# Kernel tuning notes

Hardware: AMD Instinct MI355X
Metric: run time of the kernel (lower is better)

## Reference

```python
import math
import jax, jax.numpy as jnp
from jax import lax

D_MODEL = 1024
BATCH = 8
SEQ = 2048
DEPTH = 2
DEC_BATCH = 128
DEC_SEQ = 1

W_A = D_MODEL
N_BLOCKS_A = 8
BLK_A = W_A // N_BLOCKS_A
CONV_A = 4
LRU_C = 8.0
W_B = D_MODEL // 2
CONV_B = 31
W_C = D_MODEL // 2
GS_C = 16
G_C = W_C // GS_C
P_C = 64
N_BRANCH = 3
IN_W = W_A + 2 * W_B + W_C + N_BRANCH * D_MODEL
D_FF = int(math.ceil(8 * D_MODEL / 3 / 256) * 256)
EPS = 1e-6


def rms_norm(x, g):
    xf = x.astype(jnp.float32)
    y = xf * lax.rsqrt(jnp.mean(xf * xf, axis=-1, keepdims=True) + EPS)
    return (y * g.astype(jnp.float32)).astype(x.dtype)


def layer_norm(x, g, b):
    xf = x.astype(jnp.float32)
    mu = jnp.mean(xf, axis=-1, keepdims=True)
    xc = xf - mu
    y = xc * lax.rsqrt(jnp.mean(xc * xc, axis=-1, keepdims=True) + EPS)
    return (y * g.astype(jnp.float32) + b.astype(jnp.float32)).astype(x.dtype)


def causal_dwconv(u, buf, w, b):
    k = w.shape[0]
    full = jnp.concatenate([buf.astype(u.dtype), u], axis=1)
    y = lax.conv_general_dilated(full, w[:, None, :].astype(u.dtype), window_strides=(1,), padding='VALID',
                                 dimension_numbers=('NWC', 'WIO', 'NWC'), feature_group_count=u.shape[-1])
    return y + b.astype(u.dtype), full[:, -(k - 1):]


def _lin_combine(e1, e2):
    a1, b1 = e1
    a2, b2 = e2
    return a1 * a2, a2 * b1 + b2


def _cplx_combine(e1, e2):
    a1r, a1i, b1r, b1i = e1
    a2r, a2i, b2r, b2i = e2
    return (a2r * a1r - a2i * a1i, a2r * a1i + a2i * a1r,
            a2r * b1r - a2i * b1i + b2r, a2r * b1i + a2i * b1r + b2i)


def rg_lru(u, h0, w_rg, b_rg, w_ig, b_ig, lam_a):
    n, t, w = u.shape
    ub = u.reshape(n, t, N_BLOCKS_A, BLK_A)
    r = jax.nn.sigmoid(jnp.einsum('nthi,hij->nthj', ub, w_rg).reshape(n, t, w).astype(jnp.float32) + b_rg.astype(jnp.float32))
    ig = jax.nn.sigmoid(jnp.einsum('nthi,hij->nthj', ub, w_ig).reshape(n, t, w).astype(jnp.float32) + b_ig.astype(jnp.float32))
    log_a = -LRU_C * r * jax.nn.softplus(-lam_a.astype(jnp.float32))
    a = jnp.exp(log_a)
    bx = jnp.sqrt(-jnp.expm1(2.0 * log_a)) * ig * u.astype(jnp.float32)
    bx = bx.at[:, 0].add(a[:, 0] * h0.astype(jnp.float32))
    _, h = lax.associative_scan(_lin_combine, (a, bx), axis=1)
    return h.astype(u.dtype), h[:, -1]


def s5_ssm(u, s0_re, s0_im, lam_re, lam_im, log_dt, b_re, b_im, c_re, c_im, d_skip):
    n, t, w = u.shape
    uf = u.astype(jnp.float32)
    ug = uf.reshape(n, t, G_C, GS_C)
    dt = jnp.exp(log_dt.astype(jnp.float32))[:, None]
    lr, li = lam_re.astype(jnp.float32), lam_im.astype(jnp.float32)
    mag = jnp.exp(lr * dt)
    ar, ai = mag * jnp.cos(li * dt), mag * jnp.sin(li * dt)
    den = lr * lr + li * li
    qr = ((ar - 1.0) * lr + ai * li) / den
    qi = (ai * lr - (ar - 1.0) * li) / den
    br, bi = b_re.astype(jnp.float32), b_im.astype(jnp.float32)
    bbr = qr[..., None] * br - qi[..., None] * bi
    bbi = qr[..., None] * bi + qi[..., None] * br
    xr = jnp.einsum('ntgc,gpc->ntgp', ug, bbr)
    xi = jnp.einsum('ntgc,gpc->ntgp', ug, bbi)
    s0r, s0i = s0_re.astype(jnp.float32), s0_im.astype(jnp.float32)
    xr = xr.at[:, 0].add(ar * s0r - ai * s0i)
    xi = xi.at[:, 0].add(ar * s0i + ai * s0r)
    arb = jnp.broadcast_to(ar, xr.shape)
    aib = jnp.broadcast_to(ai, xi.shape)
    _, _, sr, si = lax.associative_scan(_cplx_combine, (arb, aib, xr, xi), axis=1)
    y = (jnp.einsum('ntgp,gcp->ntgc', sr, c_re.astype(jnp.float32))
         - jnp.einsum('ntgp,gcp->ntgc', si, c_im.astype(jnp.float32))).reshape(n, t, w)
    y = y + d_skip.astype(jnp.float32) * uf
    return y.astype(u.dtype), sr[:, -1], si[:, -1]


def layer(x, conv_a, h_a, conv_b, s_re, s_im,
          g_mix, w_in, w_conv_a, b_conv_a, w_rg, b_rg, w_ig, b_ig, lam_a,
          w_dw_b, b_dw_b, ln_g_b, ln_b_b,
          lam_re, lam_im, log_dt, b_ssm_re, b_ssm_im, c_ssm_re, c_ssm_im, d_ssm, w_glu_c, b_glu_c,
          b_gate, w_pa, w_pb, w_pc, w_out, g_ffn, w_ffn_in, w_ffn_out):
    h = rms_norm(x, g_mix)
    proj = jnp.einsum('ntd,de->nte', h, w_in)
    o1, o2, o3 = W_A, W_A + 2 * W_B, W_A + 2 * W_B + W_C
    u_a, z_b, u_c, gate_in = proj[..., :o1], proj[..., o1:o2], proj[..., o2:o3], proj[..., o3:]
    c_a, new_conv_a = causal_dwconv(u_a, conv_a, w_conv_a, b_conv_a)
    y_a, new_h = rg_lru(c_a, h_a, w_rg, b_rg, w_ig, b_ig, lam_a)
    glu_b = z_b[..., :W_B] * jax.nn.sigmoid(z_b[..., W_B:])
    c_b, new_conv_b = causal_dwconv(glu_b, conv_b, w_dw_b, b_dw_b)
    y_b = jax.nn.silu(layer_norm(c_b, ln_g_b, ln_b_b))
    y_c, new_s_re, new_s_im = s5_ssm(u_c, s_re, s_im, lam_re, lam_im, log_dt, b_ssm_re, b_ssm_im, c_ssm_re, c_ssm_im, d_ssm)
    y_c = jax.nn.gelu(y_c)
    y_c = y_c * jax.nn.sigmoid(jnp.einsum('ntc,ce->nte', y_c, w_glu_c) + b_glu_c)
    gates = jax.nn.sigmoid(gate_in + b_gate)
    g_a, g_b, g_c = gates[..., :D_MODEL], gates[..., D_MODEL:2 * D_MODEL], gates[..., 2 * D_MODEL:]
    merged = (g_a * jnp.einsum('ntc,cd->ntd', y_a, w_pa)
              + g_b * jnp.einsum('ntc,cd->ntd', y_b, w_pb)
              + g_c * jnp.einsum('ntc,cd->ntd', y_c, w_pc))
    x = x + jnp.einsum('ntd,de->nte', merged, w_out)
    h2 = rms_norm(x, g_ffn)
    gu = jnp.einsum('ntd,df->ntf', h2, w_ffn_in)
    x = x + jnp.einsum('ntf,fd->ntd', jax.nn.silu(gu[..., :D_FF]) * gu[..., D_FF:], w_ffn_out)
    return x, (new_conv_a, new_h.astype(x.dtype), new_conv_b, new_s_re.astype(x.dtype), new_s_im.astype(x.dtype))


def trunk(x, states, layer_params, g_final):
    outs = ([], [], [], [], [])
    for l in range(DEPTH):
        st = [s[l] for s in states]
        x, new = layer(x, *st, *[p[l] for p in layer_params])
        for o, v in zip(outs, new):
            o.append(v)
    stacked = [jnp.stack(o, axis=0) for o in outs]
    return rms_norm(x, g_final), stacked


def setup_inputs(seed: int = 0) -> dict:
    key = jax.random.key(seed)
    ks = iter(jax.random.split(key, 64))
    f32 = jnp.float32
    L = DEPTH

    def nrm(shape, s):
        return jax.random.normal(next(ks), shape, f32) * s

    u0 = jax.random.uniform(next(ks), (L, W_A), f32, minval=0.9, maxval=0.999)
    a_base = u0 ** (1.0 / LRU_C)
    lam_a = jnp.log(a_base) - jnp.log1p(-a_base)
    lam_im = jnp.broadcast_to(jnp.pi * jnp.arange(P_C, dtype=f32), (L, G_C, P_C)) + nrm((L, G_C, P_C), 0.01)
    log_dt = jax.random.uniform(next(ks), (L, G_C), f32, minval=math.log(0.001), maxval=math.log(0.1))
    return {
        'x_prompt': nrm((BATCH, SEQ, D_MODEL), 1.0),
        'x_sample': nrm((DEC_BATCH, DEC_SEQ, D_MODEL), 1.0),
        'state_lru_conv': nrm((L, DEC_BATCH, CONV_A - 1, W_A), 1.0),
        'state_lru_h': nrm((L, DEC_BATCH, W_A), 0.5),
        'state_cfm_conv': nrm((L, DEC_BATCH, CONV_B - 1, W_B), 1.0),
        'state_ssm_re': nrm((L, DEC_BATCH, G_C, P_C), 0.1),
        'state_ssm_im': nrm((L, DEC_BATCH, G_C, P_C), 0.1),
        'g_mix': 1.0 + nrm((L, D_MODEL), 0.02),
        'w_in': nrm((L, D_MODEL, IN_W), D_MODEL ** -0.5),
        'w_conv_a': nrm((L, CONV_A, W_A), CONV_A ** -0.5),
        'b_conv_a': nrm((L, W_A), 0.01),
        'w_rg': nrm((L, N_BLOCKS_A, BLK_A, BLK_A), BLK_A ** -0.5),
        'b_rg': nrm((L, W_A), 0.01),
        'w_ig': nrm((L, N_BLOCKS_A, BLK_A, BLK_A), BLK_A ** -0.5),
        'b_ig': nrm((L, W_A), 0.01),
        'lam_a': lam_a,
        'w_dw_b': nrm((L, CONV_B, W_B), CONV_B ** -0.5),
        'b_dw_b': nrm((L, W_B), 0.01),
        'ln_g_b': 1.0 + nrm((L, W_B), 0.02),
        'ln_b_b': nrm((L, W_B), 0.01),
        'lam_re': -0.5 + nrm((L, G_C, P_C), 0.01),
        'lam_im': lam_im,
        'log_dt': log_dt,
        'b_ssm_re': nrm((L, G_C, P_C, GS_C), (2.0 * GS_C) ** -0.5),
        'b_ssm_im': nrm((L, G_C, P_C, GS_C), (2.0 * GS_C) ** -0.5),
        'c_ssm_re': nrm((L, G_C, GS_C, P_C), P_C ** -0.5),
        'c_ssm_im': nrm((L, G_C, GS_C, P_C), P_C ** -0.5),
        'd_ssm': nrm((L, W_C), 1.0),
        'w_glu_c': nrm((L, W_C, W_C), W_C ** -0.5),
        'b_glu_c': nrm((L, W_C), 0.01),
        'b_gate': nrm((L, N_BRANCH * D_MODEL), 0.01),
        'w_pa': nrm((L, W_A, D_MODEL), W_A ** -0.5),
        'w_pb': nrm((L, W_B, D_MODEL), W_B ** -0.5),
        'w_pc': nrm((L, W_C, D_MODEL), W_C ** -0.5),
        'w_out': nrm((L, D_MODEL, D_MODEL), D_MODEL ** -0.5),
        'g_ffn': 1.0 + nrm((L, D_MODEL), 0.02),
        'w_ffn_in': nrm((L, D_MODEL, 2 * D_FF), D_MODEL ** -0.5),
        'w_ffn_out': nrm((L, D_FF, D_MODEL), D_FF ** -0.5),
        'g_final': 1.0 + nrm((D_MODEL,), 0.02),
    }


def reference(x_prompt, x_sample, state_lru_conv, state_lru_h, state_cfm_conv, state_ssm_re, state_ssm_im,
              g_mix, w_in, w_conv_a, b_conv_a, w_rg, b_rg, w_ig, b_ig, lam_a,
              w_dw_b, b_dw_b, ln_g_b, ln_b_b,
              lam_re, lam_im, log_dt, b_ssm_re, b_ssm_im, c_ssm_re, c_ssm_im, d_ssm, w_glu_c, b_glu_c,
              b_gate, w_pa, w_pb, w_pc, w_out, g_ffn, w_ffn_in, w_ffn_out, g_final):
    layer_params = (g_mix, w_in, w_conv_a, b_conv_a, w_rg, b_rg, w_ig, b_ig, lam_a,
                    w_dw_b, b_dw_b, ln_g_b, ln_b_b,
                    lam_re, lam_im, log_dt, b_ssm_re, b_ssm_im, c_ssm_re, c_ssm_im, d_ssm, w_glu_c, b_glu_c,
                    b_gate, w_pa, w_pb, w_pc, w_out, g_ffn, w_ffn_in, w_ffn_out)
    dt = x_prompt.dtype
    nb = x_prompt.shape[0]
    prompt_states = (jnp.zeros((DEPTH, nb, CONV_A - 1, W_A), dt),
                     jnp.zeros((DEPTH, nb, W_A), dt),
                     jnp.zeros((DEPTH, nb, CONV_B - 1, W_B), dt),
                     jnp.zeros((DEPTH, nb, G_C, P_C), dt),
                     jnp.zeros((DEPTH, nb, G_C, P_C), dt))
    y_prompt, p_new = trunk(x_prompt, prompt_states, layer_params, g_final)
    sample_states = (state_lru_conv, state_lru_h, state_cfm_conv, state_ssm_re, state_ssm_im)
    y_sample, s_new = trunk(x_sample, sample_states, layer_params, g_final)
    p_lru_conv, p_lru_h, p_cfm_conv, p_ssm_re, p_ssm_im = p_new
    s_lru_conv, s_lru_h, s_cfm_conv, s_ssm_re, s_ssm_im = s_new
    return (y_prompt, y_sample, p_lru_conv, p_lru_h, p_cfm_conv, p_ssm_re, p_ssm_im,
            s_lru_conv, s_lru_h, s_cfm_conv, s_ssm_re, s_ssm_im)
```

## Files before the change

kernel.hip:

```cpp
#include <hip/hip_runtime.h>
#include <hip/hip_cooperative_groups.h>
#include <cstdio>
namespace cg = cooperative_groups;

#define LAS __attribute__((address_space(3)))
typedef unsigned short bf16_t;
typedef short bf16x8 __attribute__((ext_vector_type(8)));
typedef float f32x4 __attribute__((ext_vector_type(4)));
typedef unsigned u32x4 __attribute__((ext_vector_type(4)));
typedef unsigned u32x2 __attribute__((ext_vector_type(2)));

constexpr int D = 1024, SEQ = 2048, NBATCH = 8, MP = 16384, MS = 128, MT = MP + MS;
constexpr int INW = 5632, DFF = 2816, WB = 512, NG = 32, NPC = 64, NLAYER = 2;
constexpr int NCHK = 1024;
constexpr int KS5 = 384;
constexpr float EPS = 1e-6f;

constexpr size_t O_PLC = 16908288, O_PLH = 16957440, O_PCC = 16973824, O_PSR = 17219584, O_PSI = 17252352,
                 O_SLC = 17285120, O_SLH = 18071552, O_SCC = 18333696, O_SSR = 22265856, O_SSI = 22790144;

constexpr size_t SZ34 = (size_t)MT * 1024 * 2, SZ17 = (size_t)MT * 512 * 2;
constexpr size_t OFF_WIN = 0;
constexpr size_t OFF_WGT = OFF_WIN + (size_t)5632 * 1024 * 2;
constexpr size_t OFF_WGLU = OFF_WGT + (size_t)2048 * 256 * 2;
// ... 20 lines not shown
constexpr size_t OFF_SF = OFF_YB + SZ17;
constexpr size_t SZG8 = (((size_t)MT * 3072) + 255) & ~(size_t)255;
constexpr size_t OFF_GT8 = OFF_SB;
constexpr int G8_SPLIT = 11008;
static_assert((size_t)G8_SPLIT * 3072 == SZ34 && (size_t)(MT - G8_SPLIT) * 3072 <= (size_t)32 * 1024 * KS5 * 2, "gate array placement");
constexpr size_t OFF_MRG = OFF_SC;
constexpr size_t OFF_BAR = OFF_SF + SZ17;
constexpr size_t WS_END = OFF_BAR + 16384;
static_assert((size_t)32 * 1024 * 128 * 4 <= SZ17, "ends fits");
static_assert((size_t)MT * 2816 * 2 <= 3 * SZ34, "act fits");
static_assert(WS_END <= (size_t)256 * 1024 * 1024, "workspace");

constexpr int LDS_BYTES = 128 * 1024 + 1024;

struct KArgs { const float* in[39]; float* out; unsigned char* ws; };
typedef const __attribute__((address_space(4))) KArgs* KArgsP;
__device__ __forceinline__ KArgsP kargs() { auto p = __builtin_amdgcn_kernarg_segment_ptr(); asm volatile("" : "+s"(p)); return (KArgsP)p; }

__device__ __forceinline__ unsigned cvt_pk_bf16(float lo, float hi) { unsigned r; asm volatile("v_cvt_pk_bf16_f32 %0, %1, %2" : "=v"(r) : "v"(lo), "v"(hi)); return r; }
__device__ __forceinline__ bf16_t f2bf(float f) { return (bf16_t)(cvt_pk_bf16(f, 0.f) & 0xffffu); }
__device__ __forceinline__ float bf2f(unsigned b) { return __uint_as_float(b << 16); }
__device__ __forceinline__ void store8(bf16_t* p, const float* v) { u32x4 w; w.x = cvt_pk_bf16(v[0], v[1]); w.y = cvt_pk_bf16(v[2], v[3]); w.z = cvt_pk_bf16(v[4], v[5]); w.w = cvt_pk_bf16(v[6], v[7]); *(u32x4*)p = w; }
__device__ __forceinline__ void store4(bf16_t* p, const f32x4 v) { u32x2 w; w.x = cvt_pk_bf16(v[0], v[1]); w.y = cvt_pk_bf16(v[2], v[3]); *(u32x2*)p = w; }
__device__ __forceinline__ void unpack8(const u32x4 w, float* v) {
    v[0] = __uint_as_float(w.x << 16); v[1] = __uint_as_float(w.x & 0xffff0000u); v[2] = __uint_as_float(w.y << 16); v[3] = __uint_as_float(w.y & 0xffff0000u);
    v[4] = __uint_as_float(w.z << 16); v[5] = __uint_as_float(w.z & 0xffff0000u); v[6] = __uint_as_float(w.w << 16); v[7] = __uint_as_float(w.w & 0xffff0000u); }
__device__ __forceinline__ void load8(const bf16_t* p, float* v) { unpack8(*(const u32x4*)p, v); }
__device__ __forceinline__ size_t g8row(int row) { return (size_t)row * 3072 + (row >= G8_SPLIT ? SZ34 : (size_t)0); }
__device__ __forceinline__ float sigm(float x) { return __builtin_amdgcn_rcpf(1.0f + __expf(-x)); }
__device__ __forceinline__ float wave_sum(float v) { for (int o = 32; o >= 1; o >>= 1) v += __shfl_xor(v, o); return v; }

__device__ __forceinline__ int otid() { int t = threadIdx.x; asm volatile("" : "+v"(t)); return t; }
__device__ __forceinline__ int oblk() { int t = blockIdx.x; asm volatile("" : "+s"(t)); return t; }
constexpr int BM = 256, BK = 64, HALF = 128, HTB = HALF * BK * 2, NXCD = 8, WGM = 8;
__device__ __forceinline__ int lds_byte(int r, int c) { const int st = (r >> 4) * 2 + (c >> 5), rr = r & 15, cc = c & 31, ob = rr * 64 + cc * 2; return st * 1024 + (ob ^ (((ob >> 9) & 1) << 5)); }
__device__ __forceinline__ void stage_rc(int b, int& R, int& C) { const int st = b / 1024, sb = b % 1024, swz = sb ^ (((sb >> 9) & 1) << 5); R = (st >> 1) * 16 + swz / 64; C = (st & 1) * 32 + (swz % 64) / 2; }
__device__ __forceinline__ int perm32(int rho) { const int n = rho >> 4, i = rho & 15; return 8 * (i >> 2) + 4 * n + (i & 3); }

struct Unit { int pm, pn, g, sm, fin; const char* A; const char* B; };
struct Sched {
    int nM, nN, nGrp, G, c, bd; const char* A;     const char* B; size_t a_g, b_g, a_pm, b_pn; long L0 = 0, Lend = (1L << 40);
    __device__ __forceinline__ bool next(int i, Unit& u) const {
        const long L = L0 + (long)i * G + c; const int nwg = nM * nN; if (L >= (long)nwg * nGrp || L >= Lend) return false;
        const int g = (int)(L / nwg); int wgid = (int)(L % nwg);
        { const int q = nwg / NXCD, r = nwg % NXCD, xcd = wgid % NXCD, off = wgid / NXCD; wgid = (xcd < r ? xcd * (q + 1) : r * (q + 1) + (xcd - r) * q) + off; }
        const int nig = WGM * nN, gid = wgid / nig, fm = gid * WGM, gsz = (nM - fm) < WGM ? (nM - fm) : WGM;
// ... 81 lines not shown
            PG8_BAR; PG8_WAIT_L(0); PG8_MMA(1, 0, At, B0); PG8_BAR; PG8_SCHED;
            PG8_STAGE(PG8_SB(0, 1), b2 + h2B, voffB, m2);
            PG8_WAIT_V(6); PG8_BAR; PG8_MMA(1, 1, At, B1); PG8_BAR;
            PG8_LDB(B0, 1, 0); PG8_SCHED; PG8_LDA(At, 1, 0); PG8_STAGE(PG8_SA(0, 1), a2 + h2A, voffA, m2);
            PG8_WAIT_L(8); PG8_BAR; PG8_WAIT_L(0); PG8_MMA(0, 0, At, B0); PG8_BAR; PG8_SCHED;
            PG8_LDB(B1, 1, 1); PG8_STAGE(PG8_SB(1, 0), b3, voffB, m2);
            PG8_BAR; PG8_WAIT_L(0); PG8_MMA(0, 1, At, B1); PG8_BAR;
            PG8_LDA(At, 1, 1); PG8_STAGE(PG8_SA(1, 0), a3, voffA, m2);
            PG8_BAR; PG8_WAIT_L(0); PG8_MMA(1, 0, At, B0); PG8_BAR; PG8_SCHED;
            PG8_STAGE(PG8_SB(1, 1), b3 + h2B, voffB, m2);
            PG8_WAIT_V(6); PG8_BAR; PG8_MMA(1, 1, At, B1); PG8_BAR;
        }
        {
            int row0 = cur.pm * BM + wr * 64 + fr; asm volatile("" : "+v"(row0));
            const typename F::UCtx uc = E.unit_ctx(cur.pn, wc, fq, cur.g);
            typename F::Pre pre = E.row_pre(row0, fq, cur.pn, wc, cur.g);
#pragma unroll
            for (int rg = 0; rg < 8; ++rg) { const int ai = rg >> 2, m = rg & 3;
                int row = cur.pm * BM + ai * HALF + wr * 64 + m * 16 + fr;
                asm volatile("" : "+v"(row));
                typename F::Pre pre_n = pre;
                if (rg < 7) { int rown = cur.pm * BM + ((rg + 1) >> 2) * HALF + wr * 64 + ((rg + 1) & 3) * 16 + fr; asm volatile("" : "+v"(rown)); pre_n = E.row_pre(rown, fq, cur.pn, wc, cur.g); }
                asm volatile("" ::: "memory");
                typename F::State st; E.row_begin(st, pre);
#pragma unroll
                for (int n = 0; n < 2; ++n) { E.op(st, uc, row, cur.pn, cur.g, wc * 32 + 8 * fq + 4 * n, acc[ai][0][m][n], acc[ai][1][m][n]); }
                E.row_end(st, row, cur.pn, wc);
                pre = pre_n;
            }
        }
        if (!has_next) break;
        if constexpr (F::ACC_INIT) E.init(acc, nxt.pm, nxt.pn, wr, wc, fr, fq); else if (!MIX || cur.fin) {
#pragma unroll
        for (int a = 0; a < 2; ++a)
#pragma unroll
            for (int b = 0; b < 2; ++b)
#pragma unroll
                for (int m = 0; m < 4; ++m)
#pragma unroll
                    for (int n = 0; n < 2; ++n) acc[a][b][m][n] = (f32x4){0.f, 0.f, 0.f, 0.f};
        }
        cur = nxt; cA = nA; cB = nB; ++ui;
        if (MIX) { cm = nm; hA = nhA; hB = nhB; nt = cur.sm ? 8 : 16; }
    }
    PG8_WAIT_V(0);
    if (wr == 0) PG8_BAR;
    PG8_BAR;
#undef PG8_SA
#undef PG8_SB
// ... 27 lines not shown
        for (int kb = 0; kb < kw; kb += 128) {
            bf16x8 av[4], bv[4][4];
#pragma unroll
            for (int i = 0; i < 4; ++i) if (kb + 32 * i < kw) { av[i] = *(const bf16x8*)(ap + kb + 32 * i);
#pragma unroll
                for (int n = 0; n < 4; ++n) bv[i][n] = *(const bf16x8*)(bp[n] + kb + 32 * i); }
#pragma unroll
            for (int i = 0; i < 4; ++i) if (kb + 32 * i < kw) {
#pragma unroll
                for (int n = 0; n < 4; ++n) acc[n] = __builtin_amdgcn_mfma_f32_16x16x32_bf16(bv[i][n], av[i], acc[n], 0, 0, 0); }
        }
#pragma unroll
        for (int n = 0; n < 4; ++n) red[(wid * 4 + n) * 64 + lane] = acc[n];
        __syncthreads();
        if (wid == 0) {
            f32x4 sv[4];
#pragma unroll
            for (int n = 0; n < 4; ++n) { f32x4 s = red[n * 64 + lane];
#pragma unroll
                for (int w = 1; w < 8; ++w) s += red[(w * 4 + n) * 64 + lane];
                sv[n] = s; }
            const int row = MP + 16 * rg + fr; typename F::State st; E.row_begin(st, E.row_pre(row, fq, pn, wc, 0));
            const typename F::UCtx uc = E.unit_ctx(pn, wc, fq, 0);
#pragma unroll
            for (int n = 0; n < 2; ++n) E.op(st, uc, row, pn, 0, wc * 32 + 8 * fq + 4 * n, sv[n], sv[2 + n]);
            E.row_end(st, row, pn, wc);
        }
        __syncthreads();
    }
}

__device__ __forceinline__ void thin_merge(LAS unsigned char* lds, const bf16_t* YA, const bf16_t* YB, const bf16_t* YC, const bf16_t* WPA, const bf16_t* WPB, const bf16_t* WPC,
                                           const unsigned char* g8, bf16_t* mrg, const int bi, const int nb) {
    const int tid = otid(), wid = tid >> 6, lane = tid & 63, fr = lane & 15, fq = lane >> 4;
    LAS f32x4* red = (LAS f32x4*)lds;
    for (int item = bi; item < 8 * 4 * 4; item += nb) {
        const int rg = item & 7, wc = (item >> 3) & 3, pn = item >> 5, row = MP + 16 * rg + fr;
        int brow[4];
#pragma unroll
        for (int n = 0; n < 4; ++n) brow[n] = 256 * pn + 128 * (n >> 1) + 32 * wc + 8 * (fr >> 2) + 4 * (n & 1) + (fr & 3);
        f32x4 tot[4];
#pragma unroll
        for (int n = 0; n < 4; ++n) tot[n] = (f32x4){0.f, 0.f, 0.f, 0.f};
#pragma unroll
        for (int seg = 0; seg < 3; ++seg) {
            const bf16_t* A = seg == 0 ? YA : (seg == 1 ? YB : YC); const bf16_t* B = seg == 0 ? WPA : (seg == 1 ? WPB : WPC);
            const int K = seg == 0 ? 1024 : 512, kw = K >> 3, nst = kw >> 5;
            bf16x8 av[4], bv[4][4]; unsigned gw[4];
// ... 31 lines not shown
__device__ __forceinline__ f32x4 sigm4(const f32x4 x) { return (f32x4){sigm(x[0]), sigm(x[1]), sigm(x[2]), sigm(x[3])}; }
__device__ __forceinline__ float row_rs4(const float* rsq, int row, int fq) {
    const f32x4 a = *(const f32x4*)(rsq + (size_t)row * 16 + fq * 4); float s = (a[0] + a[1]) + (a[2] + a[3]);
    s += __shfl_xor(s, 16); s += __shfl_xor(s, 32); return rsqrtf(s * (1.0f / 1024.0f) + EPS);
}
__device__ __forceinline__ float rs_from4(const f32x4 a) { float s = (a[0] + a[1]) + (a[2] + a[3]); s += __shfl_xor(s, 16); s += __shfl_xor(s, 32); return rsqrtf(s * (1.0f / 1024.0f) + EPS); }
__device__ __forceinline__ float row_rs(const float* rsq, int row) {
    const f32x4* p = (const f32x4*)(rsq + (size_t)row * 16); const f32x4 a = p[0], b = p[1], c = p[2], d = p[3];
    const float s = ((a[0] + a[1]) + (a[2] + a[3])) + ((b[0] + b[1]) + (b[2] + b[3])) + ((c[0] + c[1]) + (c[2] + c[3])) + ((d[0] + d[1]) + (d[2] + d[3]));
    return rsqrtf(s * (1.0f / 1024.0f) + EPS);
}
struct StNone { };
struct StF { float x; };
struct F1 {
    typedef StF State;
    static constexpr bool ACC_INIT = false;
    typedef StNone UCtx;
    __device__ __forceinline__ UCtx unit_ctx(int, int, int, int) const { return UCtx(); }
    const float* rsq; bf16_t* ua; bf16_t* glu; bf16_t* ucg; bf16_t* ucs;
    typedef f32x4 Pre;
    __device__ __forceinline__ Pre row_pre(int row, int fq, int, int, int) const { return *(const f32x4*)(rsq + (size_t)row * 16 + fq * 4); }
    __device__ __forceinline__ void row_begin(State& st, const Pre& p) const { st.x = rs_from4(p); }
    __device__ __forceinline__ void row_end(State&, int, int, int) const {}
    __device__ __forceinline__ void op(State& st, const UCtx& uc, int row, int pn, int, int lc, f32x4& a, f32x4& b) const {
        if (row >= MT) return;
        const f32x4 va = a * st.x, vb = b * st.x;
        if (pn < 4) { bf16_t* p = ua + (size_t)row * 1024 + pn * 256 + lc; store4(p, va); store4(p + 128, vb); }
        else if (pn < 8) store4(glu + (size_t)row * 512 + (pn - 4) * 128 + lc, va * sigm4(vb));
        else {
#pragma unroll
            for (int h = 0; h < 2; ++h) { const int cc = (pn - 8) * 256 + lc + 128 * h; bf16_t* dst;
                if (row < MP) dst = ucg + ((size_t)(cc >> 4) * NCHK + (row >> 4)) * KS5 + (row & 15) * 16 + (cc & 15);
                else dst = ucs + (size_t)(row - MP) * 512 + cc;
                store4(dst, h ? vb : va); }
        }
    }
};
struct StU4 { u32x4 v; };
struct F2 {
    typedef StU4 State; typedef StU4 Pre;
    static constexpr bool ACC_INIT = false;
    struct UCtx { f32x4 brg[2], big[2], lm[2]; };
    __device__ __forceinline__ UCtx unit_ctx(int pn, int wc, int fq, int) const { UCtx u; const int ch = pn * 128 + wc * 32 + 8 * fq;
#pragma unroll
        for (int n = 0; n < 2; ++n) { u.brg[n] = *(const f32x4*)(b_rg + ch + 4 * n); u.big[n] = *(const f32x4*)(b_ig + ch + 4 * n); u.lm[n] = *(const f32x4*)(lam + ch + 4 * n); }
        return u; }
    const bf16_t* ca; const float* b_rg; const float* b_ig; const float* lam; const float* h0; bf16_t* la; bf16_t* bx; float* out_h;
    __device__ __forceinline__ Pre row_pre(int row, int fq, int pn, int wc, int) const { Pre p; p.v = *(const u32x4*)(ca + (size_t)row * 1024 + pn * 128 + wc * 32 + 8 * fq); return p; }
    __device__ __forceinline__ void row_begin(State& st, const Pre& p) const { st = p; }
    __device__ __forceinline__ void row_end(State&, int, int, int) const {}
    __device__ __forceinline__ void op(State& st, const UCtx& uc, int row, int pn, int, int lc, f32x4& a, f32x4& b) const {
        const int ch0 = pn * 128 + lc, n = (lc >> 2) & 1; const unsigned w0 = n ? st.v.z : st.v.x, w1 = n ? st.v.w : st.v.y;
        const f32x4 c4 = (f32x4){__uint_as_float(w0 << 16), __uint_as_float(w0 & 0xffff0000u), __uint_as_float(w1 << 16), __uint_as_float(w1 & 0xffff0000u)};
        const f32x4 r = sigm4(a + uc.brg[n]), ig = sigm4(b + uc.big[n]), l_a = r * uc.lm[n];
        f32x4 bxv;
#pragma unroll
        for (int j = 0; j < 4; ++j) bxv[j] = __builtin_amdgcn_sqrtf(fmaxf(1.0f - __expf(2.0f * l_a[j]), 0.f)) * ig[j] * c4[j];
        if (row < MP) { store4(la + (size_t)row * 1024 + ch0, l_a); store4(bx + (size_t)row * 1024 + ch0, bxv); }
        else { const size_t o = (size_t)(row - MP) * 1024 + ch0; const f32x4 hp = *(const f32x4*)(h0 + o); f32x4 h;
#pragma unroll
            for (int j = 0; j < 4; ++j) h[j] = __expf(l_a[j]) * hp[j] + bxv[j];
            *(f32x4*)(out_h + o) = h; store4(la + (size_t)row * 1024 + ch0, h); }
    }
};
struct FEnd {
    typedef StNone State;
    static constexpr bool ACC_INIT = false;
    typedef StNone UCtx;
    __device__ __forceinline__ UCtx unit_ctx(int, int, int, int) const { return UCtx(); }
    float* ends;
    typedef StNone Pre;
    __device__ __forceinline__ Pre row_pre(int, int, int, int, int) const { return Pre(); }
    __device__ __forceinline__ void row_begin(State&, const Pre&) const {}
    __device__ __forceinline__ void row_end(State&, int, int, int) const {}
    __device__ __forceinline__ void op(State&, const UCtx& uc, int row, int, int g, int lc, f32x4& a, f32x4&) const { *(f32x4*)(ends + ((size_t)g * NCHK + row) * 128 + lc) = a; }
};
__device__ __forceinline__ float gelu_tanh(float x) { const float u = 0.7978845608028654f * (x + 0.044715f * x * x * x); return x * sigm(2.0f * u); }
struct StU8 { u32x2 v[4]; };
struct FS5 {
    typedef StU8 State; typedef StU8 Pre;
    static constexpr bool ACC_INIT = false;
    struct UCtx { f32x4 d[2]; };
    __device__ __forceinline__ UCtx unit_ctx(int, int, int fq, int g) const { UCtx u; u.d[0] = *(const f32x4*)(dsk + g * 16 + ((8 * fq) & 15)); u.d[1] = *(const f32x4*)(dsk + g * 16 + ((8 * fq + 4) & 15)); return u; }
    const bf16_t* ucg; const float* dsk; bf16_t* yc0;
    __device__ __forceinline__ Pre row_pre(int row, int fq, int, int wc, int g) const { Pre p; const bf16_t* base = ucg + ((size_t)g * NCHK + row) * KS5 + wc * 32 + 8 * fq;
#pragma unroll
        for (int n = 0; n < 2; ++n)
#pragma unroll
            for (int h = 0; h < 2; ++h) p.v[n * 2 + h] = *(const u32x2*)(base + 128 * h + 4 * n);
        return p; }
    __device__ __forceinline__ void row_begin(State& st, const Pre& p) const { st = p; }
    __device__ __forceinline__ void row_end(State&, int, int, int) const {}
    __device__ __forceinline__ void op(State& st, const UCtx& uc, int row, int, int g, int lc, f32x4& a, f32x4& b) const {
        const int n = (lc >> 2) & 1;
#pragma unroll
        for (int h = 0; h < 2; ++h) { const int col = lc + 128 * h, i = col >> 4, c0 = col & 15; const u32x2 w = st.v[n * 2 + h];
            const f32x4 u4 = (f32x4){__uint_as_float(w.x << 16), __uint_as_float(w.x & 0xffff0000u), __uint_as_float(w.y << 16), __uint_as_float(w.y & 0xffff0000u)};
            const f32x4 y = (h ? b : a) + uc.d[n] * u4;
            store4(yc0 + (size_t)(row * 16 + i) * 512 + g * 16 + c0, (f32x4){gelu_tanh(y[0]), gelu_tanh(y[1]), gelu_tanh(y[2]), gelu_tanh(y[3])}); }
    }
};
struct F4 {
    typedef StU8 State; typedef StU8 Pre;
    static constexpr bool ACC_INIT = false;
    struct UCtx { f32x4 b[2][2]; };
    __device__ __forceinline__ UCtx unit_ctx(int pn, int wc, int fq, int) const { UCtx u; const float* p = bg + pn * 256 + wc * 32 + 8 * fq;
#pragma unroll
        for (int n = 0; n < 2; ++n)
#pragma unroll
            for (int h = 0; h < 2; ++h) u.b[n][h] = *(const f32x4*)(p + 128 * h + 4 * n);
        return u; }
    const bf16_t* yc0; const float* bg; bf16_t* yc;
    __device__ __forceinline__ Pre row_pre(int row, int fq, int pn, int wc, int) const { Pre p; const bf16_t* base = yc0 + (size_t)row * 512 + pn * 256 + wc * 32 + 8 * fq;
#pragma unroll
        for (int n = 0; n < 2; ++n)
#pragma unroll
            for (int h = 0; h < 2; ++h) p.v[n * 2 + h] = *(const u32x2*)(base + 128 * h + 4 * n);
        return p; }
    __device__ __forceinline__ void row_begin(State& st, const Pre& p) const { st = p; }
    __device__ __forceinline__ void row_end(State&, int, int, int) const {}
    __device__ __forceinline__ void op(State& st, const UCtx& uc, int row, int pn, int, int lc, f32x4& a, f32x4& b) const {
        const int n = (lc >> 2) & 1;
#pragma unroll
        for (int h = 0; h < 2; ++h) { const int col = pn * 256 + lc + 128 * h; const u32x2 w = st.v[n * 2 + h];
            const f32x4 y4 = (f32x4){__uint_as_float(w.x << 16), __uint_as_float(w.x & 0xffff0000u), __uint_as_float(w.y << 16), __uint_as_float(w.y & 0xffff0000u)};
            store4(yc + (size_t)row * 512 + col, y4 * sigm4((h ? b : a) + uc.b[n][h])); }
    }
};
struct FG8 {
    typedef StF State;
    static constexpr bool ACC_INIT = false;
    struct UCtx { f32x4 b[2][2]; };
    __device__ __forceinline__ UCtx unit_ctx(int pn, int wc, int fq, int) const { UCtx u; const float* p = bgate + pn * 256 + wc * 32 + 8 * fq;
#pragma unroll
        for (int n = 0; n < 2; ++n)
#pragma unroll
            for (int h = 0; h < 2; ++h) u.b[n][h] = *(const f32x4*)(p + 128 * h + 4 * n);
        return u; }
    const float* rsq; const float* bgate; unsigned char* g8;
    typedef f32x4 Pre;
    __device__ __forceinline__ Pre row_pre(int row, int fq, int, int, int) const { return *(const f32x4*)(rsq + (size_t)row * 16 + fq * 4); }
    __device__ __forceinline__ void row_begin(State& st, const Pre& p) const { st.x = rs_from4(p); }
    __device__ __forceinline__ void row_end(State&, int, int, int) const {}
    __device__ __forceinline__ void op(State& st, const UCtx& uc, int row, int pn, int, int lc, f32x4& a, f32x4& b) const {
#pragma unroll
        for (int h = 0; h < 2; ++h) { const int col = pn * 256 + lc + 128 * h; f32x4 g = sigm4((h ? b : a) * st.x + uc.b[(lc >> 2) & 1][h]) * 255.0f + 0.5f; g = __builtin_elementwise_max(g, (f32x4){1.f, 1.f, 1.f, 1.f});
            *(unsigned*)(g8 + g8row(row) + col) = (unsigned)g[0] | ((unsigned)g[1] << 8) | ((unsigned)g[2] << 16) | ((unsigned)g[3] << 24); }
    }
};
struct StG { unsigned w[8]; };
struct FMS {
    typedef StG State; typedef StG Pre;
    static constexpr bool ACC_INIT = false;
    typedef StNone UCtx;
    __device__ __forceinline__ UCtx unit_ctx(int, int, int, int) const { return UCtx(); }
    const unsigned char* g8; bf16_t* mrg;
    __device__ __forceinline__ Pre row_pre(int row, int fq, int pn, int wc, int seg) const { Pre p; const unsigned char* base = g8 + g8row(row) + seg * 1024 + pn * 256 + wc * 32 + 8 * fq;
#pragma unroll
        for (int n = 0; n < 2; ++n)
#pragma unroll
            for (int h = 0; h < 2; ++h) { p.w[(n * 2 + h) * 2] = *(const unsigned*)(base + 128 * h + 4 * n); p.w[(n * 2 + h) * 2 + 1] = (seg < 2) ? *(const unsigned*)(base + 1024 + 128 * h + 4 * n) : 0x01010101u; }
        return p; }
    __device__ __forceinline__ void row_begin(State& st, const Pre& p) const { st = p; }
    __device__ __forceinline__ void row_end(State&, int, int, int) const {}
    __device__ __forceinline__ void op(State& st, const UCtx& uc, int row, int pn, int seg, int lc, f32x4& a, f32x4& b) const {
        const int n = (lc >> 2) & 1;
#pragma unroll
        for (int h = 0; h < 2; ++h) { const unsigned gn = st.w[(n * 2 + h) * 2], gd = st.w[(n * 2 + h) * 2 + 1]; f32x4& v = h ? b : a;
            const f32x4 num = (f32x4){(float)(gn & 255u), (float)((gn >> 8) & 255u), (float)((gn >> 16) & 255u), (float)(gn >> 24)};
            if (seg < 2) { const f32x4 den = (f32x4){(float)(gd & 255u), (float)((gd >> 8) & 255u), (float)((gd >> 16) & 255u), (float)(gd >> 24)};
                v = v * num * (f32x4){__builtin_amdgcn_rcpf(den[0]), __builtin_amdgcn_rcpf(den[1]), __builtin_amdgcn_rcpf(den[2]), __builtin_amdgcn_rcpf(den[3])}; }
            else store4(mrg + (size_t)row * 1024 + pn * 256 + lc + 128 * h, v * num * (1.0f / 255.0f)); }
    }
};
template <bool RES> struct F6T {
    typedef StF State;
    static constexpr bool ACC_INIT = !RES;
    typedef StNone UCtx;
    __device__ __forceinline__ UCtx unit_ctx(int, int, int, int) const { return UCtx(); }
    const float* xs_p; const float* xs_s; float* xd; bf16_t* xb; float* rsq;
    typedef StNone Pre;
    __device__ __forceinline__ Pre row_pre(int, int, int, int, int) const { return Pre(); }
    __device__ __forceinline__ void row_begin(State& st, const Pre&) const { st.x = 0.f; }
    __device__ __forceinline__ void row_end(State& st, int row, int pn, int wc) const {
        float ss = st.x; ss += __shfl_xor(ss, 16); ss += __shfl_xor(ss, 32);
        if ((__lane_id()) < 16) rsq[(size_t)row * 16 + pn * 4 + wc] = ss; }
    __device__ __forceinline__ void init(f32x4 (&acc)[2][2][4][2], int pm, int pn, int wr, int wc, int fr, int fq) const {
#pragma unroll
        for (int ai = 0; ai < 2; ++ai)
#pragma unroll
            for (int m = 0; m < 4; ++m) { const int row = pm * BM + ai * HALF + wr * 64 + m * 16 + fr;
                const float* src = ((row < MP) ? xs_p + (size_t)row * 1024 : xs_s + (size_t)(row - MP) * 1024) + pn * 256 + wc * 32 + 8 * fq;
#pragma unroll
                for (int bj = 0; bj < 2; ++bj)
#pragma unroll
                    for (int n = 0; n < 2; ++n) acc[ai][bj][m][n] = *(const f32x4*)(src + 128 * bj + 4 * n); }
    }
    __device__ __forceinline__ void op(State& st, const UCtx& uc, int row, int pn, int, int lc, f32x4& a, f32x4& b) const {
        const float* src = (row < MP) ? xs_p + (size_t)row * 1024 : xs_s + (size_t)(row - MP) * 1024;
#pragma unroll
        for (int h = 0; h < 2; ++h) { const int col = pn * 256 + lc + 128 * h; f32x4 v = (h ? b : a); if (RES) v += *(const f32x4*)(src + col);
            st.x += (v[0] * v[0] + v[1] * v[1]) + (v[2] * v[2] + v[3] * v[3]);
            *(f32x4*)(xd + (size_t)row * 1024 + col) = v; store4(xb + (size_t)row * 1024 + col, v); }
    }
};
struct F7 {
    typedef StF State;
    static constexpr bool ACC_INIT = false;
    typedef StNone UCtx;
    __device__ __forceinline__ UCtx unit_ctx(int, int, int, int) const { return UCtx(); }
    const float* rsq; bf16_t* act;
    typedef f32x4 Pre;
    __device__ __forceinline__ Pre row_pre(int row, int fq, int, int, int) const { return *(const f32x4*)(rsq + (size_t)row * 16 + fq * 4); }
    __device__ __forceinline__ void row_begin(State& st, const Pre& p) const { st.x = rs_from4(p); }
    __device__ __forceinline__ void row_end(State&, int, int, int) const {}
    __device__ __forceinline__ void op(State& st, const UCtx& uc, int row, int pn, int, int lc, f32x4& a, f32x4& b) const {
        if (row >= MT) return;
        const f32x4 gte = a * st.x, up = b * st.x; store4(act + (size_t)row * DFF + pn * 128 + lc, gte * sigm4(gte) * up);
    }
};

template <int MODE> __device__ __forceinline__ int srccol(int n) {
    if (MODE == 1) { if (n >= 1024 && n < 2048) { const int q = (n - 1024) >> 8, r = (n - 1024) & 255; return r < 128 ? 1024 + 128 * q + r : 1536 + 128 * q + (r - 128); } return n; }
    if (MODE == 2) { const int t = n >> 8, r = n & 255; return r < 128 ? 128 * t + r : DFF + 128 * t + (r - 128); }
    return n;
}
template <int MODE>
__device__ __forceinline__ int conv_T(LAS float* tile, const float* src, int ldsrc, const float* scale, bf16_t* dst, int ldd, int N, int K, int nb, int bi, int base) {
    const int tid = otid(), ntn = N >> 8, ntiles = ntn * (K >> 6);
    int t = bi - (base % nb); if (t < 0) t += nb;
    const int q = tid & 63, kr = tid >> 6; f32x4 v[8]; float sc8[8];
#define CT_LOAD(tt) do { const int n0_ = ((tt) % ntn) << 8, k0_ = ((tt) / ntn) << 6, sc_ = srccol<MODE>(n0_ + 4 * q); \
        _Pragma("unroll") for (int i = 0; i < 8; ++i) { v[i] = *(const f32x4*)(src + (size_t)(k0_ + i * 8 + kr) * ldsrc + sc_); sc8[i] = scale ? scale[k0_ + i * 8 + kr] : 1.0f; } } while (0)
    if (t < ntiles) CT_LOAD(t);
    for (; t < ntiles; t += nb) {
        const int n0 = (t % ntn) << 8, k0 = (t / ntn) << 6;
#pragma unroll
        for (int i = 0; i < 8; ++i) *(LAS f32x4*)(tile + (i * 8 + kr) * 260 + 4 * q) = v[i] * sc8[i];
        __syncthreads();
        if (t + nb < ntiles) CT_LOAD(t + nb);
        { const int n = tid >> 1, kh = tid & 1;
// ... 330 lines not shown
            __builtin_amdgcn_fence(__ATOMIC_ACQUIRE, "agent");
            asm volatile("s_waitcnt vmcnt(0)" ::: "memory");
        }
    }
    __syncthreads();
}

#ifndef PROBE_DUP
#define PROBE_DUP -1
#endif
#define REP(k) for (int rep_ = 0; rep_ < ((PROBE_DUP) == (k) ? 2 : 1); ++rep_)
#define XBAR() xcd_barrier((unsigned*)(kargs()->ws + OFF_BAR), (volatile LAS unsigned*)(lds + 131072 + 512))
#define GSYNC() do { XBAR(); if ((PROBE_DUP) == 100) XBAR(); } while (0)
#ifndef PH_ONLY
#define PH_ON(n) true
#else
#define PH_ON(n) ((n) == PH_ONLY)
#endif
__global__ void __launch_bounds__(512) fwd_megakernel(KArgs a_by_value) {
    extern __shared__ __attribute__((aligned(16))) unsigned char lds_raw[];
    LAS unsigned char* lds = (LAS unsigned char*)lds_raw;
    cg::grid_group grid = cg::this_grid();
    { volatile LAS unsigned* st = (volatile LAS unsigned*)(lds + 131072 + 512); if (threadIdx.x == 0) { st[0] = 0u; st[1] = 0u; }
      if (blockIdx.x == 0) { unsigned* bar = (unsigned*)(kargs()->ws + OFF_BAR);
          for (int i = threadIdx.x; i < XCD_BAR_WORDS; i += 512) __hip_atomic_store(bar + i, 0u, __ATOMIC_RELAXED, __HIP_MEMORY_SCOPE_AGENT); }
      __syncthreads(); }
    grid.sync();
    if (threadIdx.x == 0) (void)xb_add((unsigned*)(kargs()->ws + OFF_BAR) + XB_XCNT(xb_xcc_id()), 1u);
#define WSB(off) ((bf16_t*)(ws + (off)))
#define PH_HEAD KArgsP a = kargs(); unsigned char* ws = a->ws; const int G = gridDim.x, c = oblk(); (void)G; (void)c; (void)ws;

    for (int l = 0; l < NLAYER; ++l) {
        REP(0) if (PH_ON(0)) { PH_HEAD phase0(a, l, lds); }
        GSYNC();
        REP(1) if (PH_ON(1)) { PH_HEAD
          Sched S{65, 10, 1, G, c, 0, (const char*)WSB(OFF_XB), (const char*)WSB(OFF_WIN), 0, 0, (size_t)256 * 1024 * 2, (size_t)256 * 1024 * 2};
          F1 f{(const float*)(ws + OFF_RSQ), WSB(OFF_SA), WSB(OFF_SE), WSB(OFF_UCG), WSB(OFF_UCS)};
          gemm_phase(lds, 1024, 1024, 16, S, f); }
        GSYNC();
        REP(20) if (PH_ON(20)) { PH_HEAD conv_a_phase(a, l); }
        REP(21) if (PH_ON(21)) { PH_HEAD cfm_phase(a, l, lds); }
        REP(22) if (PH_ON(22)) { PH_HEAD
          Sched S{4, 1, 32, G, c, 0, (const char*)WSB(OFF_UCG), (const char*)(ws + OFF_ET), (size_t)NCHK * KS5 * 2, (size_t)128 * 256 * 2, (size_t)256 * KS5 * 2, 0};
          FEnd f{(float*)(ws + OFF_SF)};
          gemm_phase(lds, KS5, 256, 4, S, f);
          if (G == 256) { Unit u; if (S.next(0, u)) { s5_carry_bg(a, l, lds, 2 * u.pm, u.g); s5_carry_bg(a, l, lds, 2 * u.pm + 1, u.g); } } }
        GSYNC();
        if (gridDim.x == 256) {
            REP(3) if (PH_ON(3)) { PH_HEAD
              const bool lo = c < 128;
              Sched S{64, 8, 1, 128, lo ? c : c - 128, 1, (const char*)WSB(OFF_SB), (const char*)(ws + OFF_WGT), 0, 0, (size_t)256 * 1024 * 2, (size_t)256 * 256 * 2, lo ? 0L : 384L, lo ? 384L : 512L};
// ... 80 lines not shown
          for (int i = 0; i < 4; ++i) vc[i] = vn[i];
          if (row + rstep < MT) { const int rn = row + rstep; pn4 = *(const f32x4*)(RSQ + (size_t)rn * 16 + (lane & 3) * 4);
#pragma unroll
              for (int i = 0; i < 4; ++i) vn[i] = *(const f32x4*)(a->out + (size_t)rn * 1024 + i * 256 + lane * 4); }
          float sq = (pc[0] + pc[1]) + (pc[2] + pc[3]); sq += __shfl_xor(sq, 1); sq += __shfl_xor(sq, 2);
          const float rs = rsqrtf(sq * (1.0f / 1024.0f) + EPS); float* x = a->out + (size_t)row * 1024;
#pragma unroll
          for (int i = 0; i < 4; ++i) *(f32x4*)(x + i * 256 + lane * 4) = vc[i] * rs * gv[i]; } }
}

extern "C" void kernel_launch(void* const* d_in, const int* in_sizes, int n_in, void* d_out, int out_size, void* d_ws, size_t ws_size, hipStream_t stream) {
    static int grid_blocks = 0;
    if (!grid_blocks) {
        int dev = 0, cus = 0, per_cu = 0;
        hipGetDevice(&dev);
        hipDeviceGetAttribute(&cus, hipDeviceAttributeMultiprocessorCount, dev);
        hipFuncSetAttribute((const void*)fwd_megakernel, hipFuncAttributeMaxDynamicSharedMemorySize, LDS_BYTES);
        hipOccupancyMaxActiveBlocksPerMultiprocessor(&per_cu, (const void*)fwd_megakernel, 512, LDS_BYTES);
        if (per_cu < 1) { fprintf(stderr, "occupancy query says %d blocks/CU\n", per_cu); per_cu = 1; }
        if (per_cu > 1) per_cu = 1;
        grid_blocks = cus * per_cu;
        if (n_in != 39 || ws_size < WS_END) fprintf(stderr, "kernel_launch: unexpected n_in %d / ws_size %zu (need %zu)\n", n_in, ws_size, (size_t)WS_END);
    }
    KArgs a{};
    for (int i = 0; i < 39; ++i) a.in[i] = (const float*)d_in[i];
    a.out = (float*)d_out; a.ws = (unsigned char*)d_ws;
    void* args[] = {&a};
    hipError_t e = hipLaunchCooperativeKernel((const void*)fwd_megakernel, dim3(grid_blocks), dim3(512), args, LDS_BYTES, stream);
    if (e != hipSuccess) fprintf(stderr, "cooperative launch failed: %s (grid %d)\n", hipGetErrorString(e), grid_blocks);
}
```

Before: 1.971 ms.

## Pair adjacent 4-wide bf16 epilogue stores into 16-byte writes; memset barrier on host

GEMM epilogues now keep the packed bf16 result of the first n-iteration in registers and emit a single 16-byte store covering both halves on the second iteration, instead of two 8-byte stores. This is meant to cut the number of global store instructions and improve write coalescing across all fused epilogues. Separately, zeroing of the cross-XCD barrier words moves from block 0 inside the kernel to a hipMemsetAsync before launch, and the per-XCD arrival counter is incremented before the first grid.sync. The paired store assumes the two n-slices are contiguous (p-4 addressing), and the memset adds a separate stream operation before the kernel.

```diff
diff --git a/kernel.hip b/kernel.hip
--- a/kernel.hip
+++ b/kernel.hip
@@ -66,6 +66,11 @@
 __device__ __forceinline__ float bf2f(unsigned b) { return __uint_as_float(b << 16); }
 __device__ __forceinline__ void store8(bf16_t* p, const float* v) { u32x4 w; w.x = cvt_pk_bf16(v[0], v[1]); w.y = cvt_pk_bf16(v[2], v[3]); w.z = cvt_pk_bf16(v[4], v[5]); w.w = cvt_pk_bf16(v[6], v[7]); *(u32x4*)p = w; }
 __device__ __forceinline__ void store4(bf16_t* p, const f32x4 v) { u32x2 w; w.x = cvt_pk_bf16(v[0], v[1]); w.y = cvt_pk_bf16(v[2], v[3]); *(u32x2*)p = w; }
+struct PkSt { u32x2 pk[2]; };
+template <int SLOT> __device__ __forceinline__ void wstore(PkSt& ps, const int n, bf16_t* p, const f32x4 v) {
+    u32x2 w; w.x = cvt_pk_bf16(v[0], v[1]); w.y = cvt_pk_bf16(v[2], v[3]);
+    if (n == 0) ps.pk[SLOT] = w; else { u32x4 q; q.x = ps.pk[SLOT].x; q.y = ps.pk[SLOT].y; q.z = w.x; q.w = w.y; *(u32x4*)(p - 4) = q; }
+}
 __device__ __forceinline__ void unpack8(const u32x4 w, float* v) {
     v[0] = __uint_as_float(w.x << 16); v[1] = __uint_as_float(w.x & 0xffff0000u); v[2] = __uint_as_float(w.y << 16); v[3] = __uint_as_float(w.y & 0xffff0000u);
     v[4] = __uint_as_float(w.z << 16); v[5] = __uint_as_float(w.z & 0xffff0000u); v[6] = __uint_as_float(w.w << 16); v[7] = __uint_as_float(w.w & 0xffff0000u); }
@@ -193,9 +198,9 @@
                 typename F::Pre pre_n = pre;
                 if (rg < 7) { int rown = cur.pm * BM + ((rg + 1) >> 2) * HALF + wr * 64 + ((rg + 1) & 3) * 16 + fr; asm volatile("" : "+v"(rown)); pre_n = E.row_pre(rown, fq, cur.pn, wc, cur.g); }
                 asm volatile("" ::: "memory");
-                typename F::State st; E.row_begin(st, pre);
-#pragma unroll
-                for (int n = 0; n < 2; ++n) { E.op(st, uc, row, cur.pn, cur.g, wc * 32 + 8 * fq + 4 * n, acc[ai][0][m][n], acc[ai][1][m][n]); }
+                typename F::State st; E.row_begin(st, pre); PkSt ps;
+#pragma unroll
+                for (int n = 0; n < 2; ++n) { E.op(st, ps, uc, row, cur.pn, cur.g, wc * 32 + 8 * fq + 4 * n, n, acc[ai][0][m][n], acc[ai][1][m][n]); }
                 E.row_end(st, row, cur.pn, wc);
                 pre = pre_n;
             }
@@ -269,8 +274,9 @@
                 sv[n] = s; }
             const int row = MP + 16 * rg + fr; typename F::State st; E.row_begin(st, E.row_pre(row, fq, pn, wc, 0));
             const typename F::UCtx uc = E.unit_ctx(pn, wc, fq, 0);
-#pragma unroll
-            for (int n = 0; n < 2; ++n) E.op(st, uc, row, pn, 0, wc * 32 + 8 * fq + 4 * n, sv[n], sv[2 + n]);
+            PkSt ps;
+#pragma unroll
+            for (int n = 0; n < 2; ++n) E.op(st, ps, uc, row, pn, 0, wc * 32 + 8 * fq + 4 * n, n, sv[n], sv[2 + n]);
             E.row_end(st, row, pn, wc);
         }
         __syncthreads();
@@ -348,17 +354,17 @@
     __device__ __forceinline__ Pre row_pre(int row, int fq, int, int, int) const { return *(const f32x4*)(rsq + (size_t)row * 16 + fq * 4); }
     __device__ __forceinline__ void row_begin(State& st, const Pre& p) const { st.x = rs_from4(p); }
     __device__ __forceinline__ void row_end(State&, int, int, int) const {}
-    __device__ __forceinline__ void op(State& st, const UCtx& uc, int row, int pn, int, int lc, f32x4& a, f32x4& b) const {
+    __device__ __forceinline__ void op(State& st, PkSt& ps, const UCtx& uc, int row, int pn, int, int lc, const int n, f32x4& a, f32x4& b) const {
         if (row >= MT) return;
         const f32x4 va = a * st.x, vb = b * st.x;
-        if (pn < 4) { bf16_t* p = ua + (size_t)row * 1024 + pn * 256 + lc; store4(p, va); store4(p + 128, vb); }
-        else if (pn < 8) store4(glu + (size_t)row * 512 + (pn - 4) * 128 + lc, va * sigm4(vb));
+        if (pn < 4) { bf16_t* p = ua + (size_t)row * 1024 + pn * 256 + lc; wstore<0>(ps, n, p, va); wstore<1>(ps, n, p + 128, vb); }
+        else if (pn < 8) wstore<0>(ps, n, glu + (size_t)row * 512 + (pn - 4) * 128 + lc, va * sigm4(vb));
         else {
 #pragma unroll
             for (int h = 0; h < 2; ++h) { const int cc = (pn - 8) * 256 + lc + 128 * h; bf16_t* dst;
                 if (row < MP) dst = ucg + ((size_t)(cc >> 4) * NCHK + (row >> 4)) * KS5 + (row & 15) * 16 + (cc & 15);
                 else dst = ucs + (size_t)(row - MP) * 512 + cc;
-                store4(dst, h ? vb : va); }
+                if (h) wstore<1>(ps, n, dst, vb); else wstore<0>(ps, n, dst, va); }
         }
     }
 };
@@ -375,18 +381,18 @@
     __device__ __forceinline__ Pre row_pre(int row, int fq, int pn, int wc, int) const { Pre p; p.v = *(const u32x4*)(ca + (size_t)row * 1024 + pn * 128 + wc * 32 + 8 * fq); return p; }
     __device__ __forceinline__ void row_begin(State& st, const Pre& p) const { st = p; }
     __device__ __forceinline__ void row_end(State&, int, int, int) const {}
-    __device__ __forceinline__ void op(State& st, const UCtx& uc, int row, int pn, int, int lc, f32x4& a, f32x4& b) const {
-        const int ch0 = pn * 128 + lc, n = (lc >> 2) & 1; const unsigned w0 = n ? st.v.z : st.v.x, w1 = n ? st.v.w : st.v.y;
+    __device__ __forceinline__ void op(State& st, PkSt& ps, const UCtx& uc, int row, int pn, int, int lc, const int n, f32x4& a, f32x4& b) const {
+        const int ch0 = pn * 128 + lc; const unsigned w0 = n ? st.v.z : st.v.x, w1 = n ? st.v.w : st.v.y;
         const f32x4 c4 = (f32x4){__uint_as_float(w0 << 16), __uint_as_float(w0 & 0xffff0000u), __uint_as_float(w1 << 16), __uint_as_float(w1 & 0xffff0000u)};
         const f32x4 r = sigm4(a + uc.brg[n]), ig = sigm4(b + uc.big[n]), l_a = r * uc.lm[n];
         f32x4 bxv;
 #pragma unroll
         for (int j = 0; j < 4; ++j) bxv[j] = __builtin_amdgcn_sqrtf(fmaxf(1.0f - __expf(2.0f * l_a[j]), 0.f)) * ig[j] * c4[j];
-        if (row < MP) { store4(la + (size_t)row * 1024 + ch0, l_a); store4(bx + (size_t)row * 1024 + ch0, bxv); }
+        if (row < MP) { wstore<0>(ps, n, la + (size_t)row * 1024 + ch0, l_a); wstore<1>(ps, n, bx + (size_t)row * 1024 + ch0, bxv); }
         else { const size_t o = (size_t)(row - MP) * 1024 + ch0; const f32x4 hp = *(const f32x4*)(h0 + o); f32x4 h;
 #pragma unroll
             for (int j = 0; j < 4; ++j) h[j] = __expf(l_a[j]) * hp[j] + bxv[j];
-            *(f32x4*)(out_h + o) = h; store4(la + (size_t)row * 1024 + ch0, h); }
+            *(f32x4*)(out_h + o) = h; wstore<0>(ps, n, la + (size_t)row * 1024 + ch0, h); }
     }
 };
 struct FEnd {
@@ -399,7 +405,7 @@
     __device__ __forceinline__ Pre row_pre(int, int, int, int, int) const { return Pre(); }
     __device__ __forceinline__ void row_begin(State&, const Pre&) const {}
     __device__ __forceinline__ void row_end(State&, int, int, int) const {}
-    __device__ __forceinline__ void op(State&, const UCtx& uc, int row, int, int g, int lc, f32x4& a, f32x4&) const { *(f32x4*)(ends + ((size_t)g * NCHK + row) * 128 + lc) = a; }
+    __device__ __forceinline__ void op(State&, PkSt& ps, const UCtx& uc, int row, int, int g, int lc, const int n, f32x4& a, f32x4&) const { *(f32x4*)(ends + ((size_t)g * NCHK + row) * 128 + lc) = a; }
 };
 __device__ __forceinline__ float gelu_tanh(float x) { const float u = 0.7978845608028654f * (x + 0.044715f * x * x * x); return x * sigm(2.0f * u); }
 struct StU8 { u32x2 v[4]; };
@@ -417,13 +423,13 @@
         return p; }
     __device__ __forceinline__ void row_begin(State& st, const Pre& p) const { st = p; }
     __device__ __forceinline__ void row_end(State&, int, int, int) const {}
-    __device__ __forceinline__ void op(State& st, const UCtx& uc, int row, int, int g, int lc, f32x4& a, f32x4& b) const {
-        const int n = (lc >> 2) & 1;
+    __device__ __forceinline__ void op(State& st, PkSt& ps, const UCtx& uc, int row, int, int g, int lc, const int n, f32x4& a, f32x4& b) const {
 #pragma unroll
         for (int h = 0; h < 2; ++h) { const int col = lc + 128 * h, i = col >> 4, c0 = col & 15; const u32x2 w = st.v[n * 2 + h];
             const f32x4 u4 = (f32x4){__uint_as_float(w.x << 16), __uint_as_float(w.x & 0xffff0000u), __uint_as_float(w.y << 16), __uint_as_float(w.y & 0xffff0000u)};
             const f32x4 y = (h ? b : a) + uc.d[n] * u4;
-            store4(yc0 + (size_t)(row * 16 + i) * 512 + g * 16 + c0, (f32x4){gelu_tanh(y[0]), gelu_tanh(y[1]), gelu_tanh(y[2]), gelu_tanh(y[3])}); }
+            const f32x4 gy = (f32x4){gelu_tanh(y[0]), gelu_tanh(y[1]), gelu_tanh(y[2]), gelu_tanh(y[3])}; bf16_t* dp = yc0 + (size_t)(row * 16 + i) * 512 + g * 16 + c0;
+            if (h) wstore<1>(ps, n, dp, gy); else wstore<0>(ps, n, dp, gy); }
     }
 };
 struct F4 {
@@ -445,12 +451,11 @@
         return p; }
     __device__ __forceinline__ void row_begin(State& st, const Pre& p) const { st = p; }
     __device__ __forceinline__ void row_end(State&, int, int, int) const {}
-    __device__ __forceinline__ void op(State& st, const UCtx& uc, int row, int pn, int, int lc, f32x4& a, f32x4& b) const {
-        const int n = (lc >> 2) & 1;
+    __device__ __forceinline__ void op(State& st, PkSt& ps, const UCtx& uc, int row, int pn, int, int lc, const int n, f32x4& a, f32x4& b) const {
 #pragma unroll
         for (int h = 0; h < 2; ++h) { const int col = pn * 256 + lc + 128 * h; const u32x2 w = st.v[n * 2 + h];
             const f32x4 y4 = (f32x4){__uint_as_float(w.x << 16), __uint_as_float(w.x & 0xffff0000u), __uint_as_float(w.y << 16), __uint_as_float(w.y & 0xffff0000u)};
-            store4(yc + (size_t)row * 512 + col, y4 * sigm4((h ? b : a) + uc.b[n][h])); }
+            const f32x4 yo = y4 * sigm4((h ? b : a) + uc.b[n][h]); if (h) wstore<1>(ps, n, yc + (size_t)row * 512 + col, yo); else wstore<0>(ps, n, yc + (size_t)row * 512 + col, yo); }
     }
 };
 struct FG8 {
@@ -468,7 +473,7 @@
     __device__ __forceinline__ Pre row_pre(int row, int fq, int, int, int) const { return *(const f32x4*)(rsq + (size_t)row * 16 + fq * 4); }
     __device__ __forceinline__ void row_begin(State& st, const Pre& p) const { st.x = rs_from4(p); }
     __device__ __forceinline__ void row_end(State&, int, int, int) const {}
-    __device__ __forceinline__ void op(State& st, const UCtx& uc, int row, int pn, int, int lc, f32x4& a, f32x4& b) const {
+    __device__ __forceinline__ void op(State& st, PkSt& ps, const UCtx& uc, int row, int pn, int, int lc, const int n, f32x4& a, f32x4& b) const {
 #pragma unroll
         for (int h = 0; h < 2; ++h) { const int col = pn * 256 + lc + 128 * h; f32x4 g = sigm4((h ? b : a) * st.x + uc.b[(lc >> 2) & 1][h]) * 255.0f + 0.5f; g = __builtin_elementwise_max(g, (f32x4){1.f, 1.f, 1.f, 1.f});
             *(unsigned*)(g8 + g8row(row) + col) = (unsigned)g[0] | ((unsigned)g[1] << 8) | ((unsigned)g[2] << 16) | ((unsigned)g[3] << 24); }
@@ -489,14 +494,13 @@
         return p; }
     __device__ __forceinline__ void row_begin(State& st, const Pre& p) const { st = p; }
     __device__ __forceinline__ void row_end(State&, int, int, int) const {}
-    __device__ __forceinline__ void op(State& st, const UCtx& uc, int row, int pn, int seg, int lc, f32x4& a, f32x4& b) const {
-        const int n = (lc >> 2) & 1;
+    __device__ __forceinline__ void op(State& st, PkSt& ps, const UCtx& uc, int row, int pn, int seg, int lc, const int n, f32x4& a, f32x4& b) const {
 #pragma unroll
         for (int h = 0; h < 2; ++h) { const unsigned gn = st.w[(n * 2 + h) * 2], gd = st.w[(n * 2 + h) * 2 + 1]; f32x4& v = h ? b : a;
             const f32x4 num = (f32x4){(float)(gn & 255u), (float)((gn >> 8) & 255u), (float)((gn >> 16) & 255u), (float)(gn >> 24)};
             if (seg < 2) { const f32x4 den = (f32x4){(float)(gd & 255u), (float)((gd >> 8) & 255u), (float)((gd >> 16) & 255u), (float)(gd >> 24)};
                 v = v * num * (f32x4){__builtin_amdgcn_rcpf(den[0]), __builtin_amdgcn_rcpf(den[1]), __builtin_amdgcn_rcpf(den[2]), __builtin_amdgcn_rcpf(den[3])}; }
-            else store4(mrg + (size_t)row * 1024 + pn * 256 + lc + 128 * h, v * num * (1.0f / 255.0f)); }
+            else { const f32x4 mo = v * num * (1.0f / 255.0f); bf16_t* dp = mrg + (size_t)row * 1024 + pn * 256 + lc + 128 * h; if (h) wstore<1>(ps, n, dp, mo); else wstore<0>(ps, n, dp, mo); } }
     }
 };
 template <bool RES> struct F6T {
@@ -522,12 +526,12 @@
 #pragma unroll
                     for (int n = 0; n < 2; ++n) acc[ai][bj][m][n] = *(const f32x4*)(src + 128 * bj + 4 * n); }
     }
-    __device__ __forceinline__ void op(State& st, const UCtx& uc, int row, int pn, int, int lc, f32x4& a, f32x4& b) const {
+    __device__ __forceinline__ void op(State& st, PkSt& ps, const UCtx& uc, int row, int pn, int, int lc, const int n, f32x4& a, f32x4& b) const {
         const float* src = (row < MP) ? xs_p + (size_t)row * 1024 : xs_s + (size_t)(row - MP) * 1024;
 #pragma unroll
         for (int h = 0; h < 2; ++h) { const int col = pn * 256 + lc + 128 * h; f32x4 v = (h ? b : a); if (RES) v += *(const f32x4*)(src + col);
             st.x += (v[0] * v[0] + v[1] * v[1]) + (v[2] * v[2] + v[3] * v[3]);
-            *(f32x4*)(xd + (size_t)row * 1024 + col) = v; store4(xb + (size_t)row * 1024 + col, v); }
+            *(f32x4*)(xd + (size_t)row * 1024 + col) = v; if (h) wstore<1>(ps, n, xb + (size_t)row * 1024 + col, v); else wstore<0>(ps, n, xb + (size_t)row * 1024 + col, v); }
     }
 };
 struct F7 {
@@ -540,9 +544,9 @@
     __device__ __forceinline__ Pre row_pre(int row, int fq, int, int, int) const { return *(const f32x4*)(rsq + (size_t)row * 16 + fq * 4); }
     __device__ __forceinline__ void row_begin(State& st, const Pre& p) const { st.x = rs_from4(p); }
     __device__ __forceinline__ void row_end(State&, int, int, int) const {}
-    __device__ __forceinline__ void op(State& st, const UCtx& uc, int row, int pn, int, int lc, f32x4& a, f32x4& b) const {
+    __device__ __forceinline__ void op(State& st, PkSt& ps, const UCtx& uc, int row, int pn, int, int lc, const int n, f32x4& a, f32x4& b) const {
         if (row >= MT) return;
-        const f32x4 gte = a * st.x, up = b * st.x; store4(act + (size_t)row * DFF + pn * 128 + lc, gte * sigm4(gte) * up);
+        const f32x4 gte = a * st.x, up = b * st.x; wstore<0>(ps, n, act + (size_t)row * DFF + pn * 128 + lc, gte * sigm4(gte) * up);
     }
 };
 
@@ -919,11 +923,9 @@
     LAS unsigned char* lds = (LAS unsigned char*)lds_raw;
     cg::grid_group grid = cg::this_grid();
     { volatile LAS unsigned* st = (volatile LAS unsigned*)(lds + 131072 + 512); if (threadIdx.x == 0) { st[0] = 0u; st[1] = 0u; }
-      if (blockIdx.x == 0) { unsigned* bar = (unsigned*)(kargs()->ws + OFF_BAR);
-          for (int i = threadIdx.x; i < XCD_BAR_WORDS; i += 512) __hip_atomic_store(bar + i, 0u, __ATOMIC_RELAXED, __HIP_MEMORY_SCOPE_AGENT); }
-      __syncthreads(); }
+      __syncthreads();
+      if (threadIdx.x == 0) (void)xb_add((unsigned*)(kargs()->ws + OFF_BAR) + XB_XCNT(xb_xcc_id()), 1u); }
     grid.sync();
-    if (threadIdx.x == 0) (void)xb_add((unsigned*)(kargs()->ws + OFF_BAR) + XB_XCNT(xb_xcc_id()), 1u);
 #define WSB(off) ((bf16_t*)(ws + (off)))
 #define PH_HEAD KArgsP a = kargs(); unsigned char* ws = a->ws; const int G = gridDim.x, c = oblk(); (void)G; (void)c; (void)ws;
 
@@ -1050,6 +1052,7 @@
         grid_blocks = cus * per_cu;
         if (n_in != 39 || ws_size < WS_END) fprintf(stderr, "kernel_launch: unexpected n_in %d / ws_size %zu (need %zu)\n", n_in, ws_size, (size_t)WS_END);
     }
+    (void)hipMemsetAsync((unsigned char*)d_ws + OFF_BAR, 0, 16384, stream);
     KArgs a{};
     for (int i = 0; i < 39; ++i) a.in[i] = (const float*)d_in[i];
     a.out = (float*)d_out; a.ws = (unsigned char*)d_ws;
```

After: 1.946 ms. Within noise of the previous version (-1.3%).
